# Kernel optimization log

Measured on AMD Instinct MI355X. Metric: run time of the kernel, lower is better.

Reference implementation:

```python
import jax, jax.numpy as jnp
from jax import lax
import numpy as np

D_MODEL = 1024
BATCH = 4
SEQ = 4096
DEPTH = 4
DEC_BATCH = 8
DEC_SEQ = 8192

N_EVEN = (DEPTH + 1) // 2
N_ODD = DEPTH // 2
NORM_EPS = 1e-6
CHUNK = 64
Q_BLOCK = 128

GLA_HEADS = 4
GLA_DK = D_MODEL // 8
GLA_DV = D_MODEL // 4
GLA_LR = 16
GLA_GATE_NORM = 16.0
GLA_K_TOT = GLA_HEADS * GLA_DK
GLA_V_TOT = GLA_HEADS * GLA_DV

POOL_GROUPS = 4
POOL_WINDOWS = (2, 4, 8, 16)
POOL_DG = D_MODEL // 8
POOL_W = POOL_GROUPS * POOL_DG

MLA_HEADS = 8
MLA_NOPE = D_MODEL // 16
MLA_ROPE = D_MODEL // 32
MLA_DV = D_MODEL // 16
MLA_Q_LORA = 3 * D_MODEL // 8
MLA_KV_LORA = D_MODEL // 4
MLA_W = MLA_HEADS * MLA_DV
ROPE_THETA = 10000.0

ML_HEADS = 4
ML_DH = D_MODEL // 8
ML_W = ML_HEADS * ML_DH

E_SPLITS = (GLA_K_TOT, GLA_K_TOT, GLA_V_TOT, GLA_V_TOT, 2 * GLA_LR, POOL_W, POOL_W)
E_COLS = sum(E_SPLITS)
E_OUT = GLA_V_TOT + POOL_W
O_SPLITS = (MLA_Q_LORA, MLA_KV_LORA, MLA_ROPE, MLA_W, ML_W, ML_W, ML_W, ML_W, 4 * ML_HEADS, ML_W)
O_COLS = sum(O_SPLITS)
O_OUT = MLA_W + ML_W


F32 = jnp.float32


def rmsnorm(x, g):
    xf = x.astype(F32)
    y = xf * lax.rsqrt(jnp.mean(xf * xf, axis=-1, keepdims=True) + NORM_EPS) * g.astype(F32)
    return y.astype(x.dtype)


def head_rmsnorm(o, g):
    y = o * lax.rsqrt(jnp.mean(o * o, axis=-1, keepdims=True) + NORM_EPS) * g.astype(F32)
    B, H, S, d = y.shape
    return y.transpose(0, 2, 1, 3).reshape(B, S, H * d)


def split_cols(z, sizes):
    idx = [int(i) for i in np.cumsum(sizes)[:-1]]
    return jnp.split(z, idx, axis=-1)


def to_heads(t, n_heads):
    B, S, _ = t.shape
    return t.reshape(B, S, n_heads, -1).transpose(0, 2, 1, 3)


def flip_seq(t):
    return jnp.flip(t, axis=2)


def chunk_first(t):
    B, H, S = t.shape[:3]
    t = t.reshape(B, H, S // CHUNK, CHUNK, *t.shape[3:])
    return jnp.moveaxis(t, 2, 0)


def chunk_last(t):
    t = jnp.moveaxis(t, 0, 2)
    B, H, N, L = t.shape[:4]
    return t.reshape(B, H, N * L, *t.shape[4:])


def gla_scan(q, k, v, log_a, inclusive):
    B, H, S, dk = q.shape
    dv = v.shape[-1]
    mask = jnp.tril(jnp.ones((CHUNK, CHUNK), bool), 0 if inclusive else -1)

    def step(state, inp):
        qc, kc, vc, ac = inp
        b = jnp.cumsum(ac, axis=-2)
        b_last = b[..., -1:, :]
        qe = qc * jnp.exp(b)
        a = jnp.einsum('bhid,bhjd->bhij', qe, kc * jnp.exp(-b))
        a = jnp.where(mask, a, 0.0)
        o = jnp.einsum('bhij,bhjv->bhiv', a, vc) + jnp.einsum('bhid,bhdv->bhiv', qe, state)
        state = (jnp.exp(b_last)[..., 0, :, None] * state
                 + jnp.einsum('bhjd,bhjv->bhdv', kc * jnp.exp(b_last - b), vc))
        return state, o

    init = jnp.zeros((B, H, dk, dv), F32)
    _, o = lax.scan(step, init, (chunk_first(q), chunk_first(k), chunk_first(v), chunk_first(log_a)))
    return chunk_last(o)


def mlstm_scan(q, k, v, log_i, log_f, inclusive):
    B, H, S, dk = q.shape
    dv = v.shape[-1]
    mask = jnp.tril(jnp.ones((CHUNK, CHUNK), bool), 0 if inclusive else -1)

    def step(carry, inp):
        C, n, m = carry
        qc, kc, vc, li, lf = inp
        b = jnp.cumsum(lf, axis=-1)
        g = b[..., -1]
        d = jnp.where(mask, b[..., :, None] - b[..., None, :] + li[..., None, :], -jnp.inf)
        inter = b + m[..., None]
        m_t = jnp.maximum(inter, jnp.max(d, axis=-1))
        s = jnp.einsum('bhid,bhjd->bhij', qc, kc) * jnp.exp(d - m_t[..., None])
        e = jnp.exp(inter - m_t)
        num = jnp.einsum('bhij,bhjv->bhiv', s, vc) + e[..., None] * jnp.einsum('bhid,bhdv->bhiv', qc, C)
        den = jnp.sum(s, axis=-1) + e * jnp.einsum('bhid,bhd->bhi', qc, n)
        h = num / jnp.maximum(jnp.abs(den), jnp.exp(-m_t))[..., None]
        lw = g[..., None] - b + li
        m_new = jnp.maximum(g + m, jnp.max(lw, axis=-1))
        wk = jnp.exp(lw - m_new[..., None])
        decay = jnp.exp(g + m - m_new)
        C = decay[..., None, None] * C + jnp.einsum('bhj,bhjd,bhjv->bhdv', wk, kc, vc)
        n = decay[..., None] * n + jnp.einsum('bhj,bhjd->bhd', wk, kc)
        return (C, n, m_new), h

    init = (jnp.zeros((B, H, dk, dv), F32), jnp.zeros((B, H, dk), F32), jnp.zeros((B, H), F32))
    _, h = lax.scan(step, init, (chunk_first(q), chunk_first(k), chunk_first(v),
                                 chunk_first(log_i), chunk_first(log_f)))
    return chunk_last(h)


def multiscale_pool(u, pool_w, pool_scale):
    B, S, _ = u.shape
    ug = u.astype(F32).reshape(B, S, POOL_GROUPS, POOL_DG)
    cs = jnp.concatenate([jnp.zeros_like(ug[:, :1]), jnp.cumsum(ug, axis=1)], axis=1)
    pos = jnp.arange(S)
    outs = []
    for gi, w in enumerate(POOL_WINDOWS):
        lo = jnp.clip(pos - w // 2, 0, S)
        hi = jnp.clip(pos + w // 2, 0, S)
        csg = cs[:, :, gi]
        win_sum = jnp.take(csg, hi, axis=1) - jnp.take(csg, lo, axis=1)
        cnt = (hi - lo).astype(F32)[None, :, None]
        outs.append(win_sum / cnt - ug[:, :, gi])
    pooled = jnp.stack(outs, axis=2)
    mixed = jnp.einsum('bsgc,gcd->bsgd', pooled, pool_w.astype(F32)).reshape(B, S, POOL_W)
    return mixed * pool_scale.astype(F32)


def rope_tables(S):
    inv = ROPE_THETA ** (-jnp.arange(0, MLA_ROPE, 2, dtype=F32) / MLA_ROPE)
    ang = jnp.arange(S, dtype=F32)[:, None] * inv[None, :]
    return jnp.cos(ang), jnp.sin(ang)


def apply_rope(x, cos, sin):
    xf = x.astype(F32)
    x1, x2 = jnp.split(xf, 2, axis=-1)
    return jnp.concatenate([x1 * cos - x2 * sin, x2 * cos + x1 * sin], axis=-1).astype(x.dtype)


def mla_attention(q_nope, q_rope, k_nope, k_rope, v):
    B, S, H, _ = q_nope.shape
    scale = (MLA_NOPE + MLA_ROPE) ** -0.5
    nb = S // Q_BLOCK

    def blocks(t):
        return jnp.moveaxis(t.reshape(B, nb, Q_BLOCK, *t.shape[2:]), 1, 0)

    def attend(qs):
        qn, qr = qs
        s = (jnp.einsum('bqhd,bkhd->bhqk', qn, k_nope, preferred_element_type=F32)
             + jnp.einsum('bqhr,bkr->bhqk', qr, k_rope, preferred_element_type=F32)) * scale
        p = jax.nn.softmax(s, axis=-1)
        return jnp.einsum('bhqk,bkhd->bqhd', p.astype(v.dtype), v)

    o = lax.map(attend, (blocks(q_nope), blocks(q_rope)))
    return jnp.moveaxis(o, 0, 1).reshape(B, S, H * MLA_DV)


def even_layer(h, w_in, a_up, a_bias, gla_norm_g, pool_w, pool_scale, w_out):
    B, S, _ = h.shape
    z = h @ w_in
    q, k, v, gla_gate, a_lr, pool_u, pool_gate = split_cols(z, E_SPLITS)
    q = to_heads(q, GLA_HEADS).astype(F32) * GLA_DK ** -0.5
    k = to_heads(k, GLA_HEADS).astype(F32)
    v = to_heads(v, GLA_HEADS).astype(F32)
    lr_f, lr_b = jnp.split(a_lr, 2, axis=-1)
    log_a_f = jax.nn.log_sigmoid((lr_f @ a_up[0] + a_bias[0]).astype(F32)) / GLA_GATE_NORM
    log_a_b = jax.nn.log_sigmoid((lr_b @ a_up[1] + a_bias[1]).astype(F32)) / GLA_GATE_NORM
    log_a_f = to_heads(log_a_f, GLA_HEADS)
    log_a_b = to_heads(log_a_b, GLA_HEADS)
    o = (gla_scan(q, k, v, log_a_f, True)
         + flip_seq(gla_scan(flip_seq(q), flip_seq(k), flip_seq(v), flip_seq(log_a_b), False)))
    gla_out = head_rmsnorm(o, gla_norm_g).astype(h.dtype) * jax.nn.silu(gla_gate)
    pool_out = multiscale_pool(pool_u, pool_w, pool_scale).astype(h.dtype) * jax.nn.silu(pool_gate)
    return jnp.concatenate([gla_out, pool_out], axis=-1) @ w_out


def odd_layer(h, cos, sin, w_in, q_norm_g, q_up, kv_norm_g, kv_up, if_bias, ml_norm_g, w_out):
    B, S, _ = h.shape
    z = h @ w_in
    cq, ckv, k_rope, mla_gate, mq, mk, mv, mo, mif, ml_gate = split_cols(z, O_SPLITS)
    qh = (rmsnorm(cq, q_norm_g) @ q_up).reshape(B, S, MLA_HEADS, MLA_NOPE + MLA_ROPE)
    q_nope, q_rope = qh[..., :MLA_NOPE], qh[..., MLA_NOPE:]
    kvh = (rmsnorm(ckv, kv_norm_g) @ kv_up).reshape(B, S, MLA_HEADS, MLA_NOPE + MLA_DV)
    k_nope, v_mla = kvh[..., :MLA_NOPE], kvh[..., MLA_NOPE:]
    q_rope = apply_rope(q_rope, cos[:, None, :], sin[:, None, :])
    k_rope = apply_rope(k_rope, cos, sin)
    mla_out = mla_attention(q_nope, q_rope, k_nope, k_rope, v_mla) * jax.nn.silu(mla_gate)
    q = to_heads(mq, ML_HEADS).astype(F32)
    k = to_heads(mk, ML_HEADS).astype(F32) * ML_DH ** -0.5
    v = to_heads(mv, ML_HEADS).astype(F32)
    gates = (mif.astype(F32) + if_bias.astype(F32)).reshape(B, S, 4, ML_HEADS).transpose(2, 0, 3, 1)
    li_f, li_b = gates[0], gates[1]
    lf_f, lf_b = jax.nn.log_sigmoid(gates[2]), jax.nn.log_sigmoid(gates[3])
    hm = (mlstm_scan(q, k, v, li_f, lf_f, True)
          + flip_seq(mlstm_scan(flip_seq(q), flip_seq(k), flip_seq(v), flip_seq(li_b), flip_seq(lf_b), False)))
    ml_out = head_rmsnorm(hm, ml_norm_g) * jax.nn.sigmoid(mo.astype(F32))
    ml_out = ml_out.astype(h.dtype) * jax.nn.silu(ml_gate)
    return jnp.concatenate([mla_out.astype(h.dtype), ml_out], axis=-1) @ w_out


def trunk(x, norm_g, final_norm_g, e_w_in, e_gla_a_up, e_gla_a_bias, e_gla_norm_g, e_pool_w,
          e_pool_scale, e_w_out, o_w_in, o_q_norm_g, o_q_up, o_kv_norm_g, o_kv_up, o_if_bias,
          o_mlstm_norm_g, o_w_out):
    S = x.shape[1]
    cos, sin = rope_tables(S)
    for layer in range(DEPTH):
        h = rmsnorm(x, norm_g[layer])
        i = layer // 2
        if layer % 2 == 0:
            y = even_layer(h, e_w_in[i], e_gla_a_up[i], e_gla_a_bias[i], e_gla_norm_g[i],
                           e_pool_w[i], e_pool_scale[i], e_w_out[i])
        else:
            y = odd_layer(h, cos, sin, o_w_in[i], o_q_norm_g[i], o_q_up[i], o_kv_norm_g[i], o_kv_up[i],
                          o_if_bias[i], o_mlstm_norm_g[i], o_w_out[i])
        x = x + y.astype(x.dtype)
    return rmsnorm(x, final_norm_g)


def setup_inputs(seed: int = 0) -> dict:
    key = jax.random.key(seed)
    ks = jax.random.split(key, 24)
# ... rest of the reference not shown
```

## Files before the change

kernel.hip:

```cpp
#include <hip/hip_runtime.h>
#include <hip/hip_cooperative_groups.h>
#include <cstdio>
namespace cg = cooperative_groups;

#ifndef SINGLE_LAUNCH
#define SINGLE_LAUNCH 1
#endif
#ifndef PHMASK
#define PHMASK 0xFFFF
#endif
#define PH_ON(b) ((PHMASK >> (b)) & 1)
#ifndef PROBE_GEMM
#define PROBE_GEMM 0
#endif
#ifndef PROBE_ATTN
#define PROBE_ATTN 0
#endif
#ifndef PROBE_CHAIN
#define PROBE_CHAIN 0
#endif
#ifndef PROBE_A
#define PROBE_A 0
#endif
#ifndef PROBE_B
// ... 21 lines not shown
  const float *x_prompt, *x_sample, *norm_g, *final_norm_g, *e_w_in, *e_a_up, *e_a_bias, *e_gla_norm_g,
      *e_pool_w, *e_pool_scale, *e_w_out, *o_w_in, *o_q_norm_g, *o_q_up, *o_kv_norm_g, *o_kv_up, *o_if_bias,
      *o_ml_norm_g, *o_w_out;
  float* out;
  bf16_t *WinE, *WinO, *WoutE, *WoutO, *QupT, *KVupT, *PoolWT, *AupT;
  int* counters;
  unsigned* bar;
  bf16_t *Qb, *Kt, *VtE, *Gb, *LRb, *PUb, *PGb, *TMP, *QEb, *KdTb;
  float* EB;
  bf16_t *CQb, *CKVb, *KRb, *MGb, *MQb, *MKb, *MKt, *MVt, *MOb, *MLGb, *NUMIf, *NUMIb, *Qa, *KNb, *VtA;
  float *MIF, *EBI, *WKg, *DENI, *DEC;
  int ph_lo, ph_hi;
};

typedef __bf16 hbf2 __attribute__((ext_vector_type(2)));
typedef float hf2 __attribute__((ext_vector_type(2)));
__device__ __forceinline__ bf16_t f2bf(float f) {
  __bf16 b = (__bf16)f;
  return __builtin_bit_cast(bf16_t, b);
}
__device__ __forceinline__ unsigned pk2bf(float a, float b) {
  hf2 v = {a, b};
  hbf2 r = __builtin_convertvector(v, hbf2);
  return __builtin_bit_cast(unsigned, r);
}
__device__ __forceinline__ float bf2f(bf16_t b) { return __uint_as_float(((unsigned)b) << 16); }
__device__ __forceinline__ f32x4 mfma16(bf16x8 a, bf16x8 b, f32x4 c) {
  return __builtin_amdgcn_mfma_f32_16x16x32_bf16(a, b, c, 0, 0, 0);
}
__device__ __forceinline__ float logsigmoidf_(float x) { return fminf(x, 0.f) - log1pf(__expf(-fabsf(x))); }
__device__ __forceinline__ float siluf_(float x) { return x / (1.f + __expf(-x)); }
__device__ __forceinline__ float sigmoidf_(float x) { return 1.f / (1.f + __expf(-x)); }
__device__ __forceinline__ int otid() { int t = threadIdx.x; asm volatile("" : "+v"(t)); return t; }
__device__ __forceinline__ bf16x8 zero8() { bf16x8 z = {0, 0, 0, 0, 0, 0, 0, 0}; return z; }
__device__ __forceinline__ f32x4 zero4() { f32x4 z = {0.f, 0.f, 0.f, 0.f}; return z; }

__device__ __forceinline__ int seq_pos(int tok) { return tok < T_P ? (tok & 4095) : ((tok - T_P) & 8191); }
__device__ __forceinline__ const float* xrow(const float* xa, const float* xb, int tok) {
  return tok < T_P ? xa + (long)tok * DM : xb + (long)(tok - T_P) * DM;
}


#define XB_TMO      128
#define XB_XCNT(j)  (256  + 64 * (j))
#define XB_XSUB(j)  (1280 + 64 * (j))
#define XB_XGEN(j)  (2304 + 64 * (j))
#define XB_TOP      3328
#define XB_TOPGEN   3392
#define XCD_BAR_WORDS 3456
#define XB_SPIN_CAP (1u << 22)
#define LAS __attribute__((address_space(3)))
__device__ __forceinline__ unsigned xb_ld(unsigned* p) { return __hip_atomic_load(p, __ATOMIC_RELAXED, __HIP_MEMORY_SCOPE_AGENT); }
__device__ __forceinline__ unsigned xb_add(unsigned* p, unsigned v) { return __hip_atomic_fetch_add(p, v, __ATOMIC_RELAXED, __HIP_MEMORY_SCOPE_AGENT); }
__device__ __forceinline__ unsigned xb_xcc_id() { return (unsigned)__builtin_amdgcn_s_getreg((3 << 11) | 20) & 0xFu; }
#define XB_SPIN(cond, bar) do { unsigned _sp = 0; while (cond) { __builtin_amdgcn_s_sleep(1); \
    if ((++_sp & 255u) == 0u) { if (xb_ld(&(bar)[XB_TMO])) break; if (_sp > XB_SPIN_CAP) { atomicAdd(&(bar)[XB_TMO], 1u); break; } } } } while (0)
struct XcdBarrier { unsigned* bar; unsigned x; volatile LAS unsigned* st; };
__device__ __forceinline__ XcdBarrier xcd_barrier_post(unsigned* bar, volatile LAS unsigned* st) {
  XcdBarrier b; b.bar = bar; b.x = xb_xcc_id(); b.st = st;
  if (threadIdx.x == 0) (void)xb_add(&bar[XB_XCNT(b.x)], 1u);
  return b;
}
__device__ __forceinline__ void xcd_barrier_complete(unsigned* bar, unsigned x, unsigned& nloc, unsigned& nx) {
  const unsigned G = gridDim.x * gridDim.y * gridDim.z;
  unsigned sum, cnt, mine, sp = 0u;
  for (;;) {
// ... 82 lines not shown
  long gtid = (long)blockIdx.x * 256 + otid();
  long gsize = (long)gridDim.x * 256;
  for (int l = 0; l < 2; ++l) {
    prep_weight(p.e_w_in + (long)l * DM * NE, DM, NE, NE_PAD, p.norm_g + (2 * l) * DM, p.WinE + (long)l * NE_PAD * DM, gtid, gsize);
    prep_weight(p.o_w_in + (long)l * DM * 3760, DM, NO, NO_PAD, p.norm_g + (2 * l + 1) * DM, p.WinO + (long)l * NO_PAD * DM, gtid, gsize, 1, 3760);
    prep_weight(p.e_w_out + (long)l * 1536 * DM, 1536, DM, DM, nullptr, p.WoutE + (long)l * DM * 1536, gtid, gsize);
    prep_weight(p.o_w_out + (long)l * 1024 * DM, 1024, DM, DM, nullptr, p.WoutO + (long)l * DM * 1024, gtid, gsize);
    prep_weight(p.o_q_up + (long)l * 384 * 768, 384, 768, 768, p.o_q_norm_g + l * 384, p.QupT + (long)l * 768 * 384, gtid, gsize, 2);
    prep_weight(p.o_kv_up + (long)l * 256 * 1024, 256, 1024, 1024, p.o_kv_norm_g + l * 256, p.KVupT + (long)l * 1024 * 256, gtid, gsize, 3);
    for (int gi = 0; gi < 4; ++gi)
      prep_weight(p.e_pool_w + (long)(l * 4 + gi) * 128 * 128, 128, 128, 128, nullptr, p.PoolWT + (long)(l * 4 + gi) * 128 * 128, gtid, gsize);
    for (long idx = gtid; idx < 2 * 512 * 32; idx += gsize) {
      int r = (int)(idx & 31);
      int d = (int)((idx >> 5) & 511);
      int dir = (int)(idx >> 14);
      float v = (r < 16) ? p.e_a_up[((long)(l * 2 + dir) * 16 + r) * 512 + d] : 0.f;
      p.AupT[((long)(l * 2 + dir) * 512 + d) * 32 + r] = f2bf(v);
    }
  }
  if (gtid < 16) p.counters[gtid] = 0;
}

constexpr int G_LD = 40;
constexpr int G_BUF = (128 + 256) * G_LD;

template <int AMODE, int NI, class Epi>
__device__ void gemm_phase(int Mtiles, int Ntiles, int K, const bf16_t* __restrict__ Bt, const float* xa, const float* xb,
                           const bf16_t* A1, int ld1, int K1, const bf16_t* A2, int ld2, const Epi& epi, char* smem) {
  bf16_t* sbase = (bf16_t*)smem;
  float* sR = (float*)(smem + 70144);
  const int tid = otid(), lane = tid & 63, w = tid >> 6, c = lane & 15, g = lane >> 4;
  const int wm = w >> 1, wn = w & 1;
  const int nk = K / 32;
  const int ntiles = Mtiles * Ntiles;
  for (int tile = blockIdx.x; tile < ntiles; tile += gridDim.x) {
    const int mt = tile / Ntiles, nt = tile % Ntiles;
    constexpr int BN = 32 * NI;
    const int m0 = mt * 128, n0 = nt * BN;
    f32x4 acc[4][NI];
#pragma unroll
    for (int i = 0; i < 4; ++i)
#pragma unroll
      for (int j = 0; j < NI; ++j) acc[i][j] = zero4();
    float ss[4] = {0.f, 0.f, 0.f, 0.f};
    f32x4 raf[4];
    bf16x8 rab[2];
    bf16x8 rb[NI / 2];
    const float* abase_f = (m0 < T_P) ? xa + (size_t)m0 * DM : xb + (size_t)(m0 - T_P) * DM;
    const unsigned aoff_f = (unsigned)(tid >> 3) * DM + 4 * (tid & 7);
    const unsigned boff = (unsigned)(tid >> 2) * K + 8 * (tid & 3);
    const bf16_t* bbase = Bt + (size_t)n0 * K;
#define GEMM_GLOAD(KT)                                                                              \
  {                                                                                                 \
    const int k0_ = (KT) * 32;                                                                      \
    if constexpr (AMODE == 0) {                                                                     \
      _Pragma("unroll") for (int i = 0; i < 4; ++i)                                                 \
        raf[i] = *(const f32x4*)(abase_f + k0_ + aoff_f + (unsigned)(32 * i) * DM);                 \
    } else {                                                                                        \
      const bf16_t* base_;                                                                          \
      int ld_;                                                                                      \
      if (k0_ < K1) { base_ = A1 + (size_t)m0 * ld1 + k0_; ld_ = ld1; }                             \
      else { base_ = A2 + (size_t)m0 * ld2 + (k0_ - K1); ld_ = ld2; }                               \
      _Pragma("unroll") for (int i = 0; i < 2; ++i)                                                 \
        rab[i] = *(const bf16x8*)(base_ + (unsigned)((tid >> 2) + 64 * i) * ld_ + 8 * (tid & 3));   \
    }                                                                                               \
    _Pragma("unroll") for (int i = 0; i < NI / 2; ++i)                                              \
      rb[i] = *(const bf16x8*)(bbase + k0_ + boff + (unsigned)(64 * i) * K);                        \
  }
#define GEMM_LSTORE(BUF)                                                                            \
// ... 20 lines not shown
        }                                                                                           \
        *(bf16x8*)(sA_ + ((tid >> 2) + 64 * i) * G_LD + 8 * (tid & 3)) = v;                         \
      }                                                                                             \
    }                                                                                               \
    _Pragma("unroll") for (int i = 0; i < NI / 2; ++i)                                              \
      *(bf16x8*)(sB_ + ((tid >> 2) + 64 * i) * G_LD + 8 * (tid & 3)) = rb[i];                       \
  }
    __syncthreads();
    GEMM_GLOAD(0)
    GEMM_LSTORE(0)
    __syncthreads();
    for (int kt = 0; kt < nk; ++kt) {
      if (kt + 1 < nk) GEMM_GLOAD(kt + 1)
      {
        const bf16_t* sA_ = sbase + (kt & 1) * G_BUF;
        const bf16_t* sB_ = sA_ + 128 * G_LD;
        bf16x8 af[4];
#pragma unroll
        for (int mi = 0; mi < 4; ++mi) af[mi] = *(const bf16x8*)(sA_ + (wm * 64 + mi * 16 + c) * G_LD + g * 8);
#pragma unroll
        for (int ni = 0; ni < NI; ++ni) {
          bf16x8 bfr = *(const bf16x8*)(sB_ + (wn * (16 * NI) + ni * 16 + c) * G_LD + g * 8);
#pragma unroll
          for (int mi = 0; mi < 4; ++mi) acc[mi][ni] = mfma16(af[mi], bfr, acc[mi][ni]);
        }
      }
      if (kt + 1 < nk) GEMM_LSTORE((kt + 1) & 1)
      __syncthreads();
    }
    if constexpr (AMODE == 0) {
#pragma unroll
      for (int i = 0; i < 4; ++i) {
        float sv = ss[i];
        sv += __shfl_xor(sv, 1); sv += __shfl_xor(sv, 2); sv += __shfl_xor(sv, 4);
        if ((tid & 7) == 0) sR[(tid >> 3) + 32 * i] = rsqrtf(sv / (float)K + EPS);
      }
      __syncthreads();
    } else if constexpr (AMODE == 2) {
#pragma unroll
      for (int i = 0; i < 2; ++i) {
        float sv = ss[i];
        sv += __shfl_xor(sv, 1); sv += __shfl_xor(sv, 2);
        if ((tid & 3) == 0) sR[(tid >> 2) + 64 * i] = rsqrtf(sv / (float)K + EPS);
      }
      __syncthreads();
    }
    if constexpr (Epi::staged) {
      bf16_t* sT = sbase;
      const float esc = epi.scale();
      const bool tr = epi.transposed(n0);
      if (tr) {
#pragma unroll
        for (int mi = 0; mi < 4; ++mi) {
          const int row = wm * 64 + mi * 16 + 4 * g;
          const float r0 = sR[row] * esc, r1 = sR[row + 1] * esc, r2 = sR[row + 2] * esc, r3 = sR[row + 3] * esc;
#pragma unroll
          for (int ni = 0; ni < NI; ++ni) {
            uint2 o;
            o.x = pk2bf(acc[mi][ni][0] * r0, acc[mi][ni][1] * r1);
            o.y = pk2bf(acc[mi][ni][2] * r2, acc[mi][ni][3] * r3);
            *(uint2*)(sT + (wn * (16 * NI) + ni * 16 + c) * 136 + row) = o;
          }
        }
      } else {
#pragma unroll
        for (int mi = 0; mi < 4; ++mi) {
          const int row = wm * 64 + mi * 16 + 4 * g;
          const float r0 = sR[row] * esc, r1 = sR[row + 1] * esc, r2 = sR[row + 2] * esc, r3 = sR[row + 3] * esc;
#pragma unroll
          for (int ni = 0; ni < NI; ++ni) {
            bf16_t* d = sT + row * (BN + 8) + wn * (16 * NI) + ni * 16 + c;
            d[0] = f2bf(acc[mi][ni][0] * r0);
            d[BN + 8] = f2bf(acc[mi][ni][1] * r1);
            d[2 * (BN + 8)] = f2bf(acc[mi][ni][2] * r2);
            d[3 * (BN + 8)] = f2bf(acc[mi][ni][3] * r3);
// ... 140 lines not shown
struct EpiKVUp {
  static constexpr bool staged = true;
  bf16_t *KNb, *VtA;
  __device__ float scale() const { return 1.f; }
  __device__ bool transposed(int n0) const { return n0 >= 512; }
  template <int NI> __device__ void direct(int m0, int n0, int wm, int wn, int g, int c, f32x4 (&acc)[4][NI], const float* sR) const {}
  __device__ void store_t(int tok8, int col, bf16x8 v) const { *(bf16x8*)(VtA + (size_t)(col - 512) * T_TOK + tok8) = v; }
  __device__ void store_n(int tok, int col, bf16x8 v, const bf16_t* sp) const { *(bf16x8*)(KNb + (size_t)tok * 512 + col) = v; }
};

struct EpiOut {
  static constexpr bool staged = false;
  const float *xa, *xb;
  float* out;
  bool dry;
  __device__ void operator()(int m0, int n0, int wm, int wn, int g, int c, f32x4 (&acc)[4][8], const float* sR) const {
#pragma unroll
    for (int ni = 0; ni < 8; ++ni) {
      __builtin_amdgcn_sched_barrier(0);
      const int col = n0 + wn * 128 + ni * 16 + c;
#pragma unroll
      for (int mi = 0; mi < 4; ++mi) {
        const int tok = m0 + wm * 64 + mi * 16 + 4 * g;
#pragma unroll
        for (int j = 0; j < 4; ++j) {
          float xo = xrow(xa, xb, tok + j)[col];
          if (!dry) out[(long)(tok + j) * DM + col] = xo + acc[mi][ni][j];
        }
      }
    }
  }
};

__device__ __forceinline__ float scan16(float v, int c) {
  float t;
  t = __shfl_up(v, 1, 16); if (c >= 1) v += t;
  t = __shfl_up(v, 2, 16); if (c >= 2) v += t;
  t = __shfl_up(v, 4, 16); if (c >= 4) v += t;
  t = __shfl_up(v, 8, 16); if (c >= 8) v += t;
  return v;
}

__device__ __forceinline__ float logsig_fast(float x) { return fminf(x, 0.f) - __logf(1.f + __expf(-fabsf(x))); }

__device__ void gla_intra_item(const Params& p, int li, int item, char* smem, bool dry = false) {
  const int tid = otid(), lane = tid & 63, w = tid >> 6, c = lane & 15, g = lane >> 4;
  const int ci = item >> 2, h = item & 3;
  const int tokc = ci * 64;
  const float qscale = 0.08838834764831845f;
  bf16_t* sQe = (bf16_t*)smem;
  bf16_t* sKd = sQe + 64 * 136;
  bf16_t* sA = sKd + 64 * 136;
  us4 q4[2][4];
  bf16_t kk[2][4][4];
#pragma unroll
  for (int dt = 0; dt < 2; ++dt)
#pragma unroll
    for (int tt = 0; tt < 4; ++tt) {
      q4[dt][tt] = *(const us4*)(p.Qb + (size_t)(tokc + 16 * tt + c) * 512 + h * 128 + 32 * w + 16 * dt + 4 * g);
#pragma unroll
      for (int j = 0; j < 4; ++j)
        kk[dt][tt][j] = p.Kt[(size_t)(h * 128 + 32 * w + 16 * dt + 4 * g + j) * T_TOK + tokc + 16 * tt + c];
    }
  __syncthreads();
#pragma unroll
  for (int dir = 0; dir < 2; ++dir) {
    bf16_t* QEd = (dir || dry) ? p.QEb : p.Qb;
    bf16_t* KdTd = (dir || dry) ? p.KdTb : p.Kt;
    bf16x8 aup[2];
    float bias[2][4];
#pragma unroll
    for (int dt = 0; dt < 2; ++dt) {
      aup[dt] = zero8();
      if (g < 2) aup[dt] = *(const bf16x8*)(p.AupT + ((size_t)(li * 2 + dir) * 512 + h * 128 + 32 * w + 16 * dt + c) * 32 + 8 * g);
#pragma unroll
      for (int j = 0; j < 4; ++j) bias[dt][j] = p.e_a_bias[(li * 2 + dir) * 512 + h * 128 + 32 * w + 16 * dt + 4 * g + j];
    }
    f32x4 la[2][4];
#pragma unroll
    for (int tt = 0; tt < 4; ++tt) {
      bf16x8 lrf = zero8();
      if (g < 2) lrf = *(const bf16x8*)(p.LRb + (size_t)(tokc + 16 * tt + c) * 32 + dir * 16 + 8 * g);
#pragma unroll
      for (int dt = 0; dt < 2; ++dt) la[dt][tt] = mfma16(aup[dt], lrf, zero4());
    }
#pragma unroll
    for (int dt = 0; dt < 2; ++dt)
#pragma unroll
      for (int tt = 0; tt < 4; ++tt)
#pragma unroll
        for (int j = 0; j < 4; ++j) la[dt][tt][j] = logsig_fast(la[dt][tt][j] + bias[dt][j]) * (1.f / 16.f);
    f32x4 P[2][4];
    float tot[2][4];
#pragma unroll
    for (int dt = 0; dt < 2; ++dt)
#pragma unroll
      for (int j = 0; j < 4; ++j) {
        float carry = 0.f;
#pragma unroll
        for (int tt = 0; tt < 4; ++tt) {
          float v = scan16(la[dt][tt][j], c) + carry;
          P[dt][tt][j] = v;
          carry = __shfl(v, 15, 16);
        }
        tot[dt][j] = carry;
      }
#pragma unroll
    for (int dt = 0; dt < 2; ++dt)
#pragma unroll
      for (int tt = 0; tt < 4; ++tt) {
        us4 qo, ko;
#pragma unroll
        for (int j = 0; j < 4; ++j) {
          const float b = (dir == 0) ? P[dt][tt][j] : (tot[dt][j] - P[dt][tt][j] + la[dt][tt][j]);
          qo[j] = f2bf(bf2f(q4[dt][tt][j]) * __expf(b) * qscale);
          ko[j] = f2bf(bf2f(kk[dt][tt][j]) * __expf(-b));
          KdTd[(size_t)(h * 128 + 32 * w + 16 * dt + 4 * g + j) * T_TOK + tokc + 16 * tt + c] = ko[j];
        }
        *(us4*)(QEd + (size_t)(tokc + 16 * tt + c) * 512 + h * 128 + 32 * w + 16 * dt + 4 * g) = qo;
        *(us4*)(sQe + (16 * tt + c) * 136 + 32 * w + 16 * dt + 4 * g) = qo;
        *(us4*)(sKd + (16 * tt + c) * 136 + 32 * w + 16 * dt + 4 * g) = ko;
      }
    if (c == 0) {
#pragma unroll
      for (int dt = 0; dt < 2; ++dt)
#pragma unroll
        for (int j = 0; j < 4; ++j)
          p.EB[(size_t)(dir * 1280 + ci) * 512 + h * 128 + 32 * w + 16 * dt + 4 * g + j] = __expf(tot[dt][j]);
    }
    __syncthreads();
    f32x4 accA[4];
#pragma unroll
    for (int jt = 0; jt < 4; ++jt) accA[jt] = zero4();
#pragma unroll
    for (int ks = 0; ks < 4; ++ks) {
      bf16x8 aq = *(const bf16x8*)(sQe + (16 * w + c) * 136 + 32 * ks + 8 * g);
// ... 83 lines not shown
  for (int vt = 0; vt < 2; ++vt)
#pragma unroll
    for (int dt = 0; dt < 2; ++dt)
#pragma unroll
      for (int j = 0; j < 4; ++j) sSt[(16 * vt + 4 * g + j) * 136 + 32 * w + 16 * dt + c] = f2bf(S[vt][dt][j]);
  lds_barrier();
  f32x4 o[2];
  o[0] = zero4(); o[1] = zero4();
#pragma unroll
  for (int ks = 0; ks < 4; ++ks)
#pragma unroll
    for (int vt = 0; vt < 2; ++vt) {
      bf16x8 sf = *(const bf16x8*)(sSt + (16 * vt + c) * 136 + 32 * ks + 8 * g);
      o[vt] = mfma16(r.aq[ks], sf, o[vt]);
    }
#pragma unroll
  for (int dt = 0; dt < 2; ++dt)
#pragma unroll
    for (int vt = 0; vt < 2; ++vt) {
      f32x4 a = S[vt][dt];
#pragma unroll
      for (int k2 = 0; k2 < 2; ++k2) a = mfma16(r.vf[vt][k2], r.kf[dt][k2], a);
      S[vt][dt] = a * r.eb[dt];
    }
#pragma unroll
  for (int vt = 0; vt < 2; ++vt)
#pragma unroll
    for (int j = 0; j < 4; ++j)
      if (!dry) p.TMP[(size_t)(tokc + 16 * w + 4 * g + j) * 1024 + h * 256 + sl * 32 + 16 * vt + c] = f2bf(bf2f((bf16_t)told[vt][j]) + o[vt][j]);
}

__device__ void gla_chain_item(const Params& p, int li, int item, char* smem, bool dry = false) {
  const int tid = otid(), lane = tid & 63, w = tid >> 6, c = lane & 15, g = lane >> 4;
  int s, rem;
  if (item < 256) { s = 4 + item / 32; rem = item % 32; } else { s = (item - 256) / 32; rem = (item - 256) % 32; }
  const int h = rem >> 3, sl = rem & 7;
  const int tok0 = s < 4 ? s * 4096 : T_P + (s - 4) * 8192;
  const int len = s < 4 ? 4096 : 8192;
  const int N = len / 64;
  bf16_t* sSt0 = (bf16_t*)smem;
  bf16_t* sSt1 = sSt0 + 32 * 136;
  f32x4 Sf[2][2], Sb[2][2];
#pragma unroll
  for (int a = 0; a < 2; ++a)
#pragma unroll
    for (int b = 0; b < 2; ++b) { Sf[a][b] = zero4(); Sb[a][b] = zero4(); }
  GlaRegs rf, rb;
  __syncthreads();
  gla_chain_load<0>(p, h, sl, tok0, w, c, g, rf);
  for (int step = 0; step < N; ++step) {
    const int tf = tok0 + step * 64, tb = tok0 + (N - 1 - step) * 64;
    gla_chain_load<1>(p, h, sl, tb, w, c, g, rb);
    gla_chain_compute(p, h, sl, tf, w, c, g, rf, Sf, sSt0, dry, step == (N >> 1));
    if (step + 1 < N) gla_chain_load<0>(p, h, sl, tf + 64, w, c, g, rf);
    gla_chain_compute(p, h, sl, tb, w, c, g, rb, Sb, sSt1, dry, false);
  }
}

__device__ void pool_item(const Params& p, int li, int item, char* smem, bool dry = false) {
  const int tid = otid(), lane = tid & 63, w = tid >> 6, c = lane & 15, g = lane >> 4;
  const int gi = item & 3;
  const int tile = item >> 2;
  const int tokc = tile * 64;
  const int pos0 = seq_pos(tokc);
  const int len = tokc < T_P ? 4096 : 8192;
  float* sU = (float*)smem;
  bf16_t* sP = (bf16_t*)(sU + 80 * 128);
  __syncthreads();
  for (int idx = tid; idx < 80 * 128; idx += 256) {
// ... 32 lines not shown
  }
#pragma unroll
  for (int dt = 0; dt < 8; ++dt) {
    const int d = gi * 128 + 16 * dt + c;
    const float sc = p.e_pool_scale[li * 512 + d];
#pragma unroll
    for (int j = 0; j < 4; ++j) {
      const long addr = (long)(tokc + 16 * w + 4 * g + j) * 512 + d;
      float gt = bf2f(p.PGb[addr]);
      if (!dry) p.PGb[addr] = f2bf(acc[dt][j] * sc * siluf_(gt));
    }
  }
}

__device__ void ml_intra_item(const Params& p, int li, int item, char* smem) {
  const int tid = otid(), lane = tid & 63, w = tid >> 6, c = lane & 15, g = lane >> 4;
  const int ci = item >> 2, h = item & 3;
  const int tokc = ci * 64;
  const float kscale = 0.08838834764831845f;
  bf16_t* sA = (bf16_t*)smem;
  float* sBv = (float*)(sA + 2 * 64 * 72);
  float* sCB = sBv + 128;
  __syncthreads();
  if (w < 2) {
    const int dir = w;
    const float bi = p.o_if_bias[li * 16 + dir * 4 + h];
    const float bff = p.o_if_bias[li * 16 + 8 + dir * 4 + h];
    const float* mf = p.MIF + (size_t)(tokc + lane) * 16;
    const float liv = mf[dir * 4 + h] + bi;
    const float lfv = logsig_fast(mf[8 + dir * 4 + h] + bff);
    float ps = lfv;
#pragma unroll
    for (int d = 1; d < 64; d <<= 1) {
      float t = __shfl_up(ps, d);
      if (lane >= d) ps += t;
    }
    const float total = __int_as_float(__builtin_amdgcn_readlane(__float_as_int(ps), 63));
    const float b = (dir == 0) ? ps : (total - ps + lfv);
    const float cB = liv - b;
    sBv[dir * 64 + lane] = b;
    sCB[dir * 64 + lane] = cB;
    const size_t so = (size_t)(dir * 4 + h) * T_TOK + tokc + lane;
    p.EBI[so] = __expf(b);
    p.WKg[so] = __expf(total + cB) * kscale;
    if (lane == 0) p.DEC[(dir * 4 + h) * 1280 + ci] = __expf(total);
  }
  f32x4 accA[4];
#pragma unroll
  for (int jt = 0; jt < 4; ++jt) accA[jt] = zero4();
#pragma unroll
  for (int ks = 0; ks < 4; ++ks) {
    bf16x8 aq = *(const bf16x8*)(p.MQb + (size_t)(tokc + 16 * w + c) * 512 + h * 128 + 32 * ks + 8 * g);
#pragma unroll
    for (int jt = 0; jt < 4; ++jt) {
      bf16x8 bk = *(const bf16x8*)(p.MKb + (size_t)(tokc + 16 * jt + c) * 512 + h * 128 + 32 * ks + 8 * g);
      accA[jt] = mfma16(aq, bk, accA[jt]);
    }
  }
  __syncthreads();
#pragma unroll
  for (int dir = 0; dir < 2; ++dir)
#pragma unroll
    for (int jt = 0; jt < 4; ++jt)
#pragma unroll
      for (int j = 0; j < 4; ++j) {
        const int i = 16 * w + 4 * g + j, jj = 16 * jt + c;
        const bool keep = (dir == 0) ? (jj <= i) : (jj > i);
// ... 86 lines not shown
#pragma unroll
  for (int k2 = 0; k2 < 2; ++k2) {
    float wv[8];
#pragma unroll
    for (int e = 0; e < 4; ++e) { wv[e] = r.wk[k2][0][e]; wv[4 + e] = r.wk[k2][1][e]; }
#pragma unroll
    for (int e = 0; e < 8; ++e) vfw[0][k2][e] = (short)f2bf(bf2f((bf16_t)r.vf[k2][e]) * wv[e]);
#pragma unroll
    for (int e = 0; e < 8; ++e) vfw[1][k2][e] = (c == 0) ? (short)f2bf(wv[e]) : (short)0;
  }
  lds_barrier();
  f32x4 o2[2];
  o2[0] = zero4(); o2[1] = zero4();
#pragma unroll
  for (int ks = 0; ks < 4; ++ks)
#pragma unroll
    for (int vt = 0; vt < 2; ++vt) {
      bf16x8 cf = *(const bf16x8*)(sCt + (16 * vt + c) * 136 + 32 * ks + 8 * g);
      o2[vt] = mfma16(r.aq[ks], cf, o2[vt]);
    }
#pragma unroll
  for (int dt = 0; dt < 2; ++dt)
#pragma unroll
    for (int vt = 0; vt < 2; ++vt) {
      f32x4 a = C[vt][dt] * r.dec;
#pragma unroll
      for (int k2 = 0; k2 < 2; ++k2) a = mfma16(vfw[vt][k2], r.kf[dt][k2], a);
      C[vt][dt] = a;
    }
#pragma unroll
  for (int j = 0; j < 4; ++j) {
    const float e = r.ebi[j];
    float den = e * o2[1][j];
    den = __shfl(den, lane & 48) + r.deni[j];
    const float inv = 1.f / fmaxf(fabsf(den), 1.f);
    const float hv = (bf2f((bf16_t)numi[j]) + e * o2[0][j]) * inv;
    if (!dry) NUMI[(size_t)(tokc + 16 * w + 4 * g + j) * 512 + h * 128 + sl * 16 + c] = f2bf(hv);
  }
}

__device__ void ml_chain_item(const Params& p, int li, int item, char* smem, bool dry = false) {
  const int tid = otid(), lane = tid & 63, w = tid >> 6, c = lane & 15, g = lane >> 4;
  int s, rem;
  if (item < 256) { s = 4 + item / 32; rem = item % 32; } else { s = (item - 256) / 32; rem = (item - 256) % 32; }
  const int h = rem >> 3, sl = rem & 7;
  const int tok0 = s < 4 ? s * 4096 : T_P + (s - 4) * 8192;
  const int len = s < 4 ? 4096 : 8192;
  const int N = len / 64;
  bf16_t* sCt0 = (bf16_t*)smem;
  bf16_t* sCt1 = sCt0 + 32 * 136;
  f32x4 Cf[2][2], Cb[2][2];
#pragma unroll
  for (int a = 0; a < 2; ++a)
#pragma unroll
    for (int b = 0; b < 2; ++b) { Cf[a][b] = zero4(); Cb[a][b] = zero4(); }
  MlRegs rf, rb;
  __syncthreads();
  ml_chain_load<0>(p, h, sl, tok0, w, c, g, rf);
  for (int step = 0; step < N; ++step) {
    const int tf = tok0 + step * 64, tb = tok0 + (N - 1 - step) * 64;
    ml_chain_load<1>(p, h, sl, tb, w, c, g, rb);
    ml_chain_compute<0>(p, h, sl, tf, lane, w, c, g, rf, Cf, sCt0, dry);
    if (step + 1 < N) ml_chain_load<0>(p, h, sl, tf + 64, w, c, g, rf);
    ml_chain_compute<1>(p, h, sl, tb, lane, w, c, g, rb, Cb, sCt1, dry);
  }
}

#define ATTN_GLOAD(KT)                                                                              \
  {                                                                                                 \
    const long kb = tok0 + (KT) * 64;                                                               \
    rk0 = *(const bf16x8*)(p.KNb + (kb + (tid >> 3)) * 512 + head * 64 + 8 * (tid & 7));            \
    rk1 = *(const bf16x8*)(p.KNb + (kb + 32 + (tid >> 3)) * 512 + head * 64 + 8 * (tid & 7));       \
    rkr = *(const bf16x8*)(p.KRb + (kb + (tid >> 2)) * 32 + 8 * (tid & 3));                          \
    rv0 = *(const bf16x8*)(p.VtA + (long)(head * 64 + (tid >> 3)) * T_TOK + kb + 8 * (tid & 7));     \
    rv1 = *(const bf16x8*)(p.VtA + (long)(head * 64 + 32 + (tid >> 3)) * T_TOK + kb + 8 * (tid & 7)); \
  }
__device__ void attn_item(const Params& p, int item, char* smem, bool dry = false) {
  const int tid = otid(), lane = tid & 63, w = tid >> 6, c = lane & 15, g = lane >> 4;
// ... 15 lines not shown
  f32x4 ot[4][2];
#pragma unroll
  for (int vt = 0; vt < 4; ++vt) { ot[vt][0] = zero4(); ot[vt][1] = zero4(); }
  float mrun[2] = {-1e30f, -1e30f}, lrun[2] = {0.f, 0.f};
  bf16x8 rk0, rk1, rkr, rv0, rv1;
  ATTN_GLOAD(0)
  for (int kt = 0; kt < nkv; ++kt) {
    __syncthreads();
    *(bf16x8*)(sK + (tid >> 3) * 104 + 8 * (tid & 7)) = rk0;
    *(bf16x8*)(sK + (32 + (tid >> 3)) * 104 + 8 * (tid & 7)) = rk1;
    *(bf16x8*)(sK + (tid >> 2) * 104 + 64 + 8 * (tid & 3)) = rkr;
    *(bf16x8*)(sVt + (tid >> 3) * 72 + 8 * (tid & 7)) = rv0;
    *(bf16x8*)(sVt + (32 + (tid >> 3)) * 72 + 8 * (tid & 7)) = rv1;
    __syncthreads();
    if (kt + 1 < nkv) ATTN_GLOAD(kt + 1)
    f32x4 st[4][2];
#pragma unroll
    for (int k4 = 0; k4 < 4; ++k4) { st[k4][0] = zero4(); st[k4][1] = zero4(); }
#pragma unroll
    for (int ks = 0; ks < 3; ++ks)
#pragma unroll
      for (int k4 = 0; k4 < 4; ++k4) {
        bf16x8 kf = *(const bf16x8*)(sK + (16 * k4 + c) * 104 + 32 * ks + 8 * g);
        st[k4][0] = mfma16(kf, qf[0][ks], st[k4][0]);
        st[k4][1] = mfma16(kf, qf[1][ks], st[k4][1]);
      }
#pragma unroll
    for (int nt = 0; nt < 2; ++nt) {
      float mx = -1e30f;
#pragma unroll
      for (int k4 = 0; k4 < 4; ++k4)
#pragma unroll
        for (int j = 0; j < 4; ++j) mx = fmaxf(mx, st[k4][nt][j]);
      mx = fmaxf(mx, __shfl_xor(mx, 16));
      mx = fmaxf(mx, __shfl_xor(mx, 32));
      const float mn = fmaxf(mrun[nt], mx);
      const float alpha = __builtin_amdgcn_exp2f(mrun[nt] - mn);
      mrun[nt] = mn;
      float psum = 0.f;
#pragma unroll
      for (int k4 = 0; k4 < 4; ++k4)
#pragma unroll
        for (int j = 0; j < 4; ++j) {
          float pv = __builtin_amdgcn_exp2f(st[k4][nt][j] - mn);
          st[k4][nt][j] = pv;
          psum += pv;
        }
      lrun[nt] = lrun[nt] * alpha + psum;
#pragma unroll
      for (int vt = 0; vt < 4; ++vt) ot[vt][nt] = ot[vt][nt] * alpha;
    }
#pragma unroll
    for (int k2 = 0; k2 < 2; ++k2) {
      bf16x8 pb[2];
#pragma unroll
      for (int nt = 0; nt < 2; ++nt) {
        typedef __attribute__((ext_vector_type(4))) unsigned u32x4;
        u32x4 pk;
        pk[0] = pk2bf(st[2 * k2][nt][0], st[2 * k2][nt][1]);
        pk[1] = pk2bf(st[2 * k2][nt][2], st[2 * k2][nt][3]);
        pk[2] = pk2bf(st[2 * k2 + 1][nt][0], st[2 * k2 + 1][nt][1]);
        pk[3] = pk2bf(st[2 * k2 + 1][nt][2], st[2 * k2 + 1][nt][3]);
        pb[nt] = __builtin_bit_cast(bf16x8, pk);
      }
#pragma unroll
      for (int vt = 0; vt < 4; ++vt) {
        us4 lo = *(const us4*)(sVt + (16 * vt + c) * 72 + 32 * k2 + 4 * g);
        us4 hi = *(const us4*)(sVt + (16 * vt + c) * 72 + 32 * k2 + 16 + 4 * g);
        bf16x8 av;
#pragma unroll
        for (int e = 0; e < 4; ++e) { av[e] = (short)lo[e]; av[4 + e] = (short)hi[e]; }
        ot[vt][0] = mfma16(av, pb[0], ot[vt][0]);
        ot[vt][1] = mfma16(av, pb[1], ot[vt][1]);
      }
    }
  }
#pragma unroll
  for (int nt = 0; nt < 2; ++nt) {
    float lt = lrun[nt];
    lt += __shfl_xor(lt, 16);
    lt += __shfl_xor(lt, 32);
    const float inv = 1.f / lt;
    const long tok = qrow0 + 16 * nt + c;
#pragma unroll
    for (int vt = 0; vt < 4; ++vt) {
      bf16_t* gp = p.MGb + tok * 512 + head * 64 + 16 * vt + 4 * g;
      us4 gt = *(const us4*)gp;
      us4 o;
#pragma unroll
      for (int j = 0; j < 4; ++j) o[j] = f2bf(ot[vt][nt][j] * inv * siluf_(bf2f(gt[j])));
      if (!dry) *(us4*)gp = o;
    }
  }
}

__device__ void phase_gla_combine(const Params& p, int li, bool dry = false) {
  const int tid_ = otid(); const int lane = tid_ & 63, w = tid_ >> 6;
  for (int tok = blockIdx.x * 4 + w; tok < T_TOK; tok += gridDim.x * 4) {
    const bf16_t* tp = p.TMP + (long)tok * 1024 + 16 * lane;
    bf16_t* gp = p.Gb + (long)tok * 1024 + 16 * lane;
    bf16x8 o0 = *(const bf16x8*)tp, o1 = *(const bf16x8*)(tp + 8);
    bf16x8 g0 = *(const bf16x8*)gp, g1 = *(const bf16x8*)(gp + 8);
    float ov[16], gv[16];
#pragma unroll
    for (int e = 0; e < 8; ++e) {
      ov[e] = bf2f((bf16_t)o0[e]); ov[8 + e] = bf2f((bf16_t)o1[e]);
      gv[e] = bf2f((bf16_t)g0[e]); gv[8 + e] = bf2f((bf16_t)g1[e]);
    }
    float ss = 0.f;
#pragma unroll
    for (int e = 0; e < 16; ++e) ss += ov[e] * ov[e];
    ss += __shfl_xor(ss, 1); ss += __shfl_xor(ss, 2); ss += __shfl_xor(ss, 4); ss += __shfl_xor(ss, 8);
    const float rs = rsqrtf(ss * (1.f / 256.f) + EPS);
    const float* ng = p.e_gla_norm_g + li * 256 + ((16 * lane) & 255);
    bf16x8 r0, r1;
#pragma unroll
    for (int e = 0; e < 8; ++e) {
      r0[e] = (short)f2bf(ov[e] * rs * ng[e] * siluf_(gv[e]));
      r1[e] = (short)f2bf(ov[8 + e] * rs * ng[8 + e] * siluf_(gv[8 + e]));
    }
    if (!dry) { *(bf16x8*)gp = r0;
    *(bf16x8*)(gp + 8) = r1; }
  }
}

__device__ void phase_ml_combine(const Params& p, int li, bool dry = false) {
  const int tid_ = otid(); const int lane = tid_ & 63, w = tid_ >> 6;
  for (int tok = blockIdx.x * 4 + w; tok < T_TOK; tok += gridDim.x * 4) {
    const long off = (long)tok * 512 + 8 * lane;
    bf16x8 hv = *(const bf16x8*)(p.NUMIf + off);
    bf16x8 hb = *(const bf16x8*)(p.NUMIb + off);
    bf16x8 mo = *(const bf16x8*)(p.MOb + off);
    bf16x8 mg = *(const bf16x8*)(p.MLGb + off);
    float hf[8];
    float ss = 0.f;
#pragma unroll
    for (int e = 0; e < 8; ++e) { hf[e] = bf2f((bf16_t)hv[e]) + bf2f((bf16_t)hb[e]); ss += hf[e] * hf[e]; }
    ss += __shfl_xor(ss, 1); ss += __shfl_xor(ss, 2); ss += __shfl_xor(ss, 4); ss += __shfl_xor(ss, 8);
    const float rs = rsqrtf(ss * (1.f / 128.f) + EPS);
    const float* ng = p.o_ml_norm_g + li * 128 + ((8 * lane) & 127);
    bf16x8 r;
#pragma unroll
    for (int e = 0; e < 8; ++e)
      r[e] = (short)f2bf(hf[e] * rs * ng[e] * sigmoidf_(bf2f((bf16_t)mo[e])) * siluf_(bf2f((bf16_t)mg[e])));
    if (!dry) *(bf16x8*)(p.MLGb + off) = r;
  }
}

__device__ void phase_final(const Params& p, bool dry = false) {
  const int tid_ = otid(); const int lane = tid_ & 63, w = tid_ >> 6;
  for (int tok = blockIdx.x * 4 + w; tok < T_TOK; tok += gridDim.x * 4) {
    float* xp = p.out + (long)tok * DM;
    float4 v[4];
    float ss = 0.f;
#pragma unroll
    for (int i = 0; i < 4; ++i) {
      v[i] = *(const float4*)(xp + 4 * lane + 256 * i);
      ss += v[i].x * v[i].x + v[i].y * v[i].y + v[i].z * v[i].z + v[i].w * v[i].w;
    }
#pragma unroll
    for (int d = 1; d < 64; d <<= 1) ss += __shfl_xor(ss, d);
    const float rs = rsqrtf(ss * (1.f / 1024.f) + EPS);
#pragma unroll
    for (int i = 0; i < 4; ++i) {
      float4 gq = *(const float4*)(p.final_norm_g + 4 * lane + 256 * i);
      float4 o;
      o.x = v[i].x * rs * gq.x; o.y = v[i].y * rs * gq.y; o.z = v[i].z * rs * gq.z; o.w = v[i].w * rs * gq.w;
      if (!dry) *(float4*)(xp + 4 * lane + 256 * i) = o;
    }
  }
}

__device__ void run_phase(const Params& p, int ph, char* smem) {
  if (ph == 0) { if (PH_ON(0)) phase_prep(p); return; }
  if (ph == NPHASE - 1) { if (PROBE_B) phase_final(p, true); if (PH_ON(11)) phase_final(p); return; }
  const int q = ph - 1;
  const int layer = (q < 5) ? 0 : (q < 12) ? 1 : (q < 17) ? 2 : 3;
  const int sub = (q < 5) ? q : (q < 12) ? q - 5 : (q < 17) ? q - 12 : q - 17;
  const int li = layer >> 1;
  const float* xa = (layer == 0) ? p.x_prompt : p.out;
  const float* xb = (layer == 0) ? p.x_sample : p.out + (long)T_P * DM;
  if ((layer & 1) == 0) {
    if (sub == 0) {
      EpiEvenIn e{p.Qb, p.Kt, p.VtE, p.Gb, p.LRb, p.PUb, p.PGb};
      for (int rep = 0; rep < 1 + PROBE_GEMM; ++rep)
      if (PH_ON(1)) gemm_phase<0, 8>(T_TOK / 128, NE_PAD / 256, DM, p.WinE + (long)li * NE_PAD * DM, xa, xb, nullptr, 0, 0, nullptr, 0, e, smem);
    } else if (sub == 1) {
#if PROBE_A
      for (int item = blockIdx.x; item < 5120; item += gridDim.x) gla_intra_item(p, li, item, smem, true);
#endif
#if PROBE_B
      for (int item = blockIdx.x; item < 5120; item += gridDim.x) pool_item(p, li, item, smem, true);
#endif
      for (int item = blockIdx.x; item < 5120 + 5120; item += gridDim.x) {
// ... 161 lines not shown
```

Measured before the change: 18.15 ms.

## Remap GEMM and chain work items per XCD and use direct bpermute shuffles

GEMM tile scheduling now keys off blockIdx&7, so each XCD handles a contiguous band of M-tiles, and the GLA and mLSTM chain items are re-indexed the same way so related sequence/head work shares one XCD's L2. All __shfl/__shfl_xor/__shfl_up calls are replaced with explicit ds_bpermute helpers, which skip the generic width and bounds handling. The GEMM remap assumes Mtiles and gridDim are multiples of 8, and the unguarded bpermute with lane-d relies on the existing lane checks to discard wrapped values.

```diff
diff --git a/kernel.hip b/kernel.hip
--- a/kernel.hip
+++ b/kernel.hip
@@ -77,6 +77,8 @@
 __device__ __forceinline__ float siluf_(float x) { return x / (1.f + __expf(-x)); }
 __device__ __forceinline__ float sigmoidf_(float x) { return 1.f / (1.f + __expf(-x)); }
 __device__ __forceinline__ int otid() { int t = threadIdx.x; asm volatile("" : "+v"(t)); return t; }
+__device__ __forceinline__ float bperm(int srclane, float v) { return __int_as_float(__builtin_amdgcn_ds_bpermute(srclane << 2, __float_as_int(v))); }
+__device__ __forceinline__ float sxor(float v, int m, int lane) { return bperm(lane ^ m, v); }
 __device__ __forceinline__ bf16x8 zero8() { bf16x8 z = {0, 0, 0, 0, 0, 0, 0, 0}; return z; }
 __device__ __forceinline__ f32x4 zero4() { f32x4 z = {0.f, 0.f, 0.f, 0.f}; return z; }
 
@@ -225,9 +227,10 @@
   const int tid = otid(), lane = tid & 63, w = tid >> 6, c = lane & 15, g = lane >> 4;
   const int wm = w >> 1, wn = w & 1;
   const int nk = K / 32;
-  const int ntiles = Mtiles * Ntiles;
-  for (int tile = blockIdx.x; tile < ntiles; tile += gridDim.x) {
-    const int mt = tile / Ntiles, nt = tile % Ntiles;
+  const int xcd = blockIdx.x & 7, lb0 = blockIdx.x >> 3, nlb = gridDim.x >> 3;
+  const int mper = Mtiles >> 3;
+  for (int lt = lb0; lt < mper * Ntiles; lt += nlb) {
+    const int mt = xcd * mper + lt / Ntiles, nt = lt % Ntiles;
     constexpr int BN = 32 * NI;
     const int m0 = mt * 128, n0 = nt * BN;
     f32x4 acc[4][NI];
@@ -314,7 +317,7 @@
 #pragma unroll
       for (int i = 0; i < 4; ++i) {
         float sv = ss[i];
-        sv += __shfl_xor(sv, 1); sv += __shfl_xor(sv, 2); sv += __shfl_xor(sv, 4);
+        sv += sxor(sv, 1, lane); sv += sxor(sv, 2, lane); sv += sxor(sv, 4, lane);
         if ((tid & 7) == 0) sR[(tid >> 3) + 32 * i] = rsqrtf(sv / (float)K + EPS);
       }
       __syncthreads();
@@ -322,7 +325,7 @@
 #pragma unroll
       for (int i = 0; i < 2; ++i) {
         float sv = ss[i];
-        sv += __shfl_xor(sv, 1); sv += __shfl_xor(sv, 2);
+        sv += sxor(sv, 1, lane); sv += sxor(sv, 2, lane);
         if ((tid & 3) == 0) sR[(tid >> 2) + 64 * i] = rsqrtf(sv / (float)K + EPS);
       }
       __syncthreads();
@@ -529,12 +532,12 @@
   }
 };
 
-__device__ __forceinline__ float scan16(float v, int c) {
+__device__ __forceinline__ float scan16(float v, int c, int lane) {
   float t;
-  t = __shfl_up(v, 1, 16); if (c >= 1) v += t;
-  t = __shfl_up(v, 2, 16); if (c >= 2) v += t;
-  t = __shfl_up(v, 4, 16); if (c >= 4) v += t;
-  t = __shfl_up(v, 8, 16); if (c >= 8) v += t;
+  t = bperm(lane - 1, v); if (c >= 1) v += t;
+  t = bperm(lane - 2, v); if (c >= 2) v += t;
+  t = bperm(lane - 4, v); if (c >= 4) v += t;
+  t = bperm(lane - 8, v); if (c >= 8) v += t;
   return v;
 }
 
@@ -596,9 +599,9 @@
         float carry = 0.f;
 #pragma unroll
         for (int tt = 0; tt < 4; ++tt) {
-          float v = scan16(la[dt][tt][j], c) + carry;
+          float v = scan16(la[dt][tt][j], c, lane) + carry;
           P[dt][tt][j] = v;
-          carry = __shfl(v, 15, 16);
+          carry = bperm(lane | 15, v);
         }
         tot[dt][j] = carry;
       }
@@ -748,9 +751,10 @@
 
 __device__ void gla_chain_item(const Params& p, int li, int item, char* smem, bool dry = false) {
   const int tid = otid(), lane = tid & 63, w = tid >> 6, c = lane & 15, g = lane >> 4;
-  int s, rem;
-  if (item < 256) { s = 4 + item / 32; rem = item % 32; } else { s = (item - 256) / 32; rem = (item - 256) % 32; }
-  const int h = rem >> 3, sl = rem & 7;
+  const int xr = item >> 3;
+  const int pair = (item & 7) + 8 * (xr >> 3), sl = xr & 7;
+  const int s = pair < 32 ? 4 + (pair >> 2) : ((pair - 32) >> 2);
+  const int h = pair & 3;
   const int tok0 = s < 4 ? s * 4096 : T_P + (s - 4) * 8192;
   const int len = s < 4 ? 4096 : 8192;
   const int N = len / 64;
@@ -849,7 +853,7 @@
     float ps = lfv;
 #pragma unroll
     for (int d = 1; d < 64; d <<= 1) {
-      float t = __shfl_up(ps, d);
+      float t = bperm(lane - d, ps);
       if (lane >= d) ps += t;
     }
     const float total = __int_as_float(__builtin_amdgcn_readlane(__float_as_int(ps), 63));
@@ -1002,7 +1006,7 @@
   for (int j = 0; j < 4; ++j) {
     const float e = r.ebi[j];
     float den = e * o2[1][j];
-    den = __shfl(den, lane & 48) + r.deni[j];
+    den = bperm(lane & 48, den) + r.deni[j];
     const float inv = 1.f / fmaxf(fabsf(den), 1.f);
     const float hv = (bf2f((bf16_t)numi[j]) + e * o2[0][j]) * inv;
     if (!dry) NUMI[(size_t)(tokc + 16 * w + 4 * g + j) * 512 + h * 128 + sl * 16 + c] = f2bf(hv);
@@ -1011,9 +1015,10 @@
 
 __device__ void ml_chain_item(const Params& p, int li, int item, char* smem, bool dry = false) {
   const int tid = otid(), lane = tid & 63, w = tid >> 6, c = lane & 15, g = lane >> 4;
-  int s, rem;
-  if (item < 256) { s = 4 + item / 32; rem = item % 32; } else { s = (item - 256) / 32; rem = (item - 256) % 32; }
-  const int h = rem >> 3, sl = rem & 7;
+  const int xr = item >> 3;
+  const int pair = (item & 7) + 8 * (xr >> 3), sl = xr & 7;
+  const int s = pair < 32 ? 4 + (pair >> 2) : ((pair - 32) >> 2);
+  const int h = pair & 3;
   const int tok0 = s < 4 ? s * 4096 : T_P + (s - 4) * 8192;
   const int len = s < 4 ? 4096 : 8192;
   const int N = len / 64;
@@ -1095,8 +1100,8 @@
       for (int k4 = 0; k4 < 4; ++k4)
 #pragma unroll
         for (int j = 0; j < 4; ++j) mx = fmaxf(mx, st[k4][nt][j]);
-      mx = fmaxf(mx, __shfl_xor(mx, 16));
-      mx = fmaxf(mx, __shfl_xor(mx, 32));
+      mx = fmaxf(mx, sxor(mx, 16, lane));
+      mx = fmaxf(mx, sxor(mx, 32, lane));
       const float mn = fmaxf(mrun[nt], mx);
       const float alpha = __builtin_amdgcn_exp2f(mrun[nt] - mn);
       mrun[nt] = mn;
@@ -1141,8 +1146,8 @@
 #pragma unroll
   for (int nt = 0; nt < 2; ++nt) {
     float lt = lrun[nt];
-    lt += __shfl_xor(lt, 16);
-    lt += __shfl_xor(lt, 32);
+    lt += sxor(lt, 16, lane);
+    lt += sxor(lt, 32, lane);
     const float inv = 1.f / lt;
     const long tok = qrow0 + 16 * nt + c;
 #pragma unroll
@@ -1173,7 +1178,7 @@
     float ss = 0.f;
 #pragma unroll
     for (int e = 0; e < 16; ++e) ss += ov[e] * ov[e];
-    ss += __shfl_xor(ss, 1); ss += __shfl_xor(ss, 2); ss += __shfl_xor(ss, 4); ss += __shfl_xor(ss, 8);
+    ss += sxor(ss, 1, lane); ss += sxor(ss, 2, lane); ss += sxor(ss, 4, lane); ss += sxor(ss, 8, lane);
     const float rs = rsqrtf(ss * (1.f / 256.f) + EPS);
     const float* ng = p.e_gla_norm_g + li * 256 + ((16 * lane) & 255);
     bf16x8 r0, r1;
@@ -1199,7 +1204,7 @@
     float ss = 0.f;
 #pragma unroll
     for (int e = 0; e < 8; ++e) { hf[e] = bf2f((bf16_t)hv[e]) + bf2f((bf16_t)hb[e]); ss += hf[e] * hf[e]; }
-    ss += __shfl_xor(ss, 1); ss += __shfl_xor(ss, 2); ss += __shfl_xor(ss, 4); ss += __shfl_xor(ss, 8);
+    ss += sxor(ss, 1, lane); ss += sxor(ss, 2, lane); ss += sxor(ss, 4, lane); ss += sxor(ss, 8, lane);
     const float rs = rsqrtf(ss * (1.f / 128.f) + EPS);
     const float* ng = p.o_ml_norm_g + li * 128 + ((8 * lane) & 127);
     bf16x8 r;
@@ -1222,7 +1227,7 @@
       ss += v[i].x * v[i].x + v[i].y * v[i].y + v[i].z * v[i].z + v[i].w * v[i].w;
     }
 #pragma unroll
-    for (int d = 1; d < 64; d <<= 1) ss += __shfl_xor(ss, d);
+    for (int d = 1; d < 64; d <<= 1) ss += sxor(ss, d, lane);
     const float rs = rsqrtf(ss * (1.f / 1024.f) + EPS);
 #pragma unroll
     for (int i = 0; i < 4; ++i) {
```

After: 17.53 ms. 1.04x faster.
